# Kernel tuning notes

Hardware: AMD Instinct MI355X
Metric: run time of the kernel (lower is better)

## Reference

```python
import jax, jax.numpy as jnp
from jax import lax

D_MODEL = 1024
BATCH = 8
SEQ = 8192
DEPTH = 4

GRID_W = 64
CTX_LEN = 256
N_MIXERS = 3
N_A_LAYERS = (DEPTH + 2) // 3
N_B_LAYERS = (DEPTH + 1) // 3
N_C_LAYERS = DEPTH // 3

D_FF = 4 * D_MODEL
N_MOD = 6
EPS = 1e-6
ROPE_BASE = 10000.0
Q_BLOCK = 128
NEG_INF = -1e30

MLA_HEADS = 16
MLA_Q_RANK = 256
MLA_KV_RANK = 128
MLA_NOPE = 64
MLA_ROPE = 32
MLA_V = 64

SWA_Q_HEADS = 16
SWA_KV_HEADS = 4
SWA_HEAD_DIM = 64
SWA_WINDOW = 128
SWA_BLOCK = 128

NA_HEADS = 16
NA_HEAD_DIM = 64
NA_ROWS = 8
NA_COLS = 16


def rmsnorm(x, g):
    x32 = x.astype(jnp.float32)
    y = x32 * lax.rsqrt(jnp.mean(x32 * x32, axis=-1, keepdims=True) + EPS)
    return (y * g.astype(jnp.float32)).astype(x.dtype)


def modulate(h, shift, scale):
    return h * (1 + scale) + shift


def axial_rope_angles(n_tokens, rot_dim):
    t = jnp.arange(n_tokens, dtype=jnp.int32)
    row = (t // GRID_W).astype(jnp.float32)
    col = (t % GRID_W).astype(jnp.float32)
    n_freq = rot_dim // 4
    inv_freq = ROPE_BASE ** (-jnp.arange(n_freq, dtype=jnp.float32) / n_freq)
    ang = jnp.concatenate([row[:, None] * inv_freq, col[:, None] * inv_freq], axis=-1)
    return jnp.cos(ang), jnp.sin(ang)


def apply_rope(x, cos, sin):
    x32 = x.astype(jnp.float32).reshape(x.shape[:-1] + (x.shape[-1] // 2, 2))
    x1, x2 = x32[..., 0], x32[..., 1]
    c = cos[None, :, None, :]
    s = sin[None, :, None, :]
    out = jnp.stack([x1 * c - x2 * s, x1 * s + x2 * c], axis=-1)
    return out.reshape(x.shape).astype(x.dtype)


def ctx_attention(q, k, v, scale):
    s = jnp.einsum('bqhd,bkhd->bhqk', q, k, preferred_element_type=jnp.float32) * scale
    p = jax.nn.softmax(s, axis=-1).astype(v.dtype)
    return jnp.einsum('bhqk,bkhd->bqhd', p, v)


def mla_queries(q_lat, qa_g, w_qb, rope):
    b, n, _ = q_lat.shape
    q = (rmsnorm(q_lat, qa_g) @ w_qb).reshape(b, n, MLA_HEADS, MLA_NOPE + MLA_ROPE)
    q_nope, q_pe = q[..., :MLA_NOPE], q[..., MLA_NOPE:]
    if rope is not None:
        q_pe = apply_rope(q_pe, rope[0], rope[1])
    return jnp.concatenate([q_nope, q_pe], axis=-1)


def mla_keys_values(kv_lat, k_pe, kva_g, w_kvb, rope):
    b, n, _ = kv_lat.shape
    kv = (rmsnorm(kv_lat, kva_g) @ w_kvb).reshape(b, n, MLA_HEADS, MLA_NOPE + MLA_V)
    k_nope, v = kv[..., :MLA_NOPE], kv[..., MLA_NOPE:]
    k_pe = k_pe[:, :, None, :]
    if rope is not None:
        k_pe = apply_rope(k_pe, rope[0], rope[1])
    k = jnp.concatenate([k_nope, jnp.broadcast_to(k_pe, k_nope.shape[:-1] + (MLA_ROPE,))], axis=-1)
    return k, v


def mixer_mla(h, hc, w_in, qa_g, w_qb, kva_g, w_kvb, w_o, need_ctx):
    b, n, _ = h.shape
    L = hc.shape[1]
    scale = (MLA_NOPE + MLA_ROPE) ** -0.5
    rope = axial_rope_angles(n, MLA_ROPE)
    q_lat, kv_lat, k_pe = jnp.split(h @ w_in, [MLA_Q_RANK, MLA_Q_RANK + MLA_KV_RANK], axis=-1)
    q = mla_queries(q_lat, qa_g, w_qb, rope)
    k, v = mla_keys_values(kv_lat, k_pe, kva_g, w_kvb, rope)
    if need_ctx:
        qc_lat, kvc_lat, kc_pe = jnp.split(hc @ w_in, [MLA_Q_RANK, MLA_Q_RANK + MLA_KV_RANK], axis=-1)
    else:
        kvc_lat, kc_pe = jnp.split(hc @ w_in[:, MLA_Q_RANK:], [MLA_KV_RANK], axis=-1)
    kc, vc = mla_keys_values(kvc_lat, kc_pe, kva_g, w_kvb, None)
    k_all = jnp.concatenate([kc, k], axis=1)
    v_all = jnp.concatenate([vc, v], axis=1)
    nb = n // Q_BLOCK
    qb = q.reshape(b, nb, Q_BLOCK, MLA_HEADS, MLA_NOPE + MLA_ROPE).transpose(1, 0, 2, 3, 4)

    def block(qi):
        s = jnp.einsum('bqhd,bkhd->bhqk', qi, k_all, preferred_element_type=jnp.float32) * scale
        p = jax.nn.softmax(s, axis=-1).astype(v_all.dtype)
        return jnp.einsum('bhqk,bkhd->bqhd', p, v_all)

    o = lax.map(block, qb)
    y = o.transpose(1, 0, 2, 3, 4).reshape(b, n, MLA_HEADS * MLA_V) @ w_o
    yc = None
    if need_ctx:
        qc = mla_queries(qc_lat, qa_g, w_qb, None)
        yc = ctx_attention(qc, kc, vc, scale).reshape(b, L, MLA_HEADS * MLA_V) @ w_o
    return y, yc


def mixer_swa(h, hc, w_qkv, sink, w_o, need_ctx):
    b, n, _ = h.shape
    L = hc.shape[1]
    grp = SWA_Q_HEADS // SWA_KV_HEADS
    dq = SWA_Q_HEADS * SWA_HEAD_DIM
    dkv = SWA_KV_HEADS * SWA_HEAD_DIM
    scale = SWA_HEAD_DIM ** -0.5
    cos, sin = axial_rope_angles(n, SWA_HEAD_DIM)
    q, k, v = jnp.split(h @ w_qkv, [dq, dq + dkv], axis=-1)
    q = apply_rope(q.reshape(b, n, SWA_Q_HEADS, SWA_HEAD_DIM), cos, sin)
    q = q.reshape(b, n, SWA_KV_HEADS, grp, SWA_HEAD_DIM)
    k = apply_rope(k.reshape(b, n, SWA_KV_HEADS, SWA_HEAD_DIM), cos, sin)
    v = v.reshape(b, n, SWA_KV_HEADS, SWA_HEAD_DIM)
    kc, vc = jnp.split(hc @ w_qkv[:, dq:], [dkv], axis=-1)
    kc = kc.reshape(b, L, SWA_KV_HEADS, SWA_HEAD_DIM)
    vc = vc.reshape(b, L, SWA_KV_HEADS, SWA_HEAD_DIM)
    sink_g = sink.astype(jnp.float32).reshape(SWA_KV_HEADS, grp)
    pad = ((0, 0), (SWA_BLOCK, SWA_BLOCK), (0, 0), (0, 0))
    kp = jnp.pad(k, pad)
    vp = jnp.pad(v, pad)
    n_band = 3 * SWA_BLOCK

    def block(bi):
        start = bi * SWA_BLOCK
        qi = lax.dynamic_slice_in_dim(q, start, SWA_BLOCK, axis=1)
        ki = lax.dynamic_slice_in_dim(kp, start, n_band, axis=1)
        vi = lax.dynamic_slice_in_dim(vp, start, n_band, axis=1)
        qpos = start + jnp.arange(SWA_BLOCK)
        kpos = start - SWA_BLOCK + jnp.arange(n_band)
        valid = (kpos >= 0)[None, :] & (kpos < n)[None, :] & (jnp.abs(qpos[:, None] - kpos[None, :]) <= SWA_WINDOW)
        s_loc = jnp.einsum('bqhgd,bkhd->bhgqk', qi, ki, preferred_element_type=jnp.float32) * scale
        s_loc = jnp.where(valid, s_loc, NEG_INF)
        s_ctx = jnp.einsum('bqhgd,bkhd->bhgqk', qi, kc, preferred_element_type=jnp.float32) * scale
        s_sink = jnp.broadcast_to(sink_g[None, :, :, None, None], s_loc.shape[:-1] + (1,))
        p = jax.nn.softmax(jnp.concatenate([s_loc, s_ctx, s_sink], axis=-1), axis=-1)
        p_loc = p[..., :n_band].astype(v.dtype)
        p_ctx = p[..., n_band:n_band + L].astype(v.dtype)
        return (jnp.einsum('bhgqk,bkhd->bqhgd', p_loc, vi)
                + jnp.einsum('bhgqk,bkhd->bqhgd', p_ctx, vc))

    o = lax.map(block, jnp.arange(n // SWA_BLOCK))
    y = o.transpose(1, 0, 2, 3, 4, 5).reshape(b, n, dq) @ w_o
    yc = None
    if need_ctx:
        qc = (hc @ w_qkv[:, :dq]).reshape(b, L, SWA_KV_HEADS, grp, SWA_HEAD_DIM)
        s = jnp.einsum('bqhgd,bkhd->bhgqk', qc, kc, preferred_element_type=jnp.float32) * scale
        s_sink = jnp.broadcast_to(sink_g[None, :, :, None, None], s.shape[:-1] + (1,))
        p = jax.nn.softmax(jnp.concatenate([s, s_sink], axis=-1), axis=-1)[..., :L].astype(vc.dtype)
        yc = jnp.einsum('bhgqk,bkhd->bqhgd', p, vc).reshape(b, L, dq) @ w_o
    return y, yc


def mixer_na(h, hc, w_qkv, rel_bias, w_o, need_ctx):
    b, n, _ = h.shape
    L = hc.shape[1]
    rows = n // GRID_W
    kh = min(NA_ROWS, rows)
    dm = NA_HEADS * NA_HEAD_DIM
    scale = NA_HEAD_DIM ** -0.5
    q, k, v = jnp.split(h @ w_qkv, [dm, 2 * dm], axis=-1)
    grid = (b, rows, GRID_W, NA_HEADS, NA_HEAD_DIM)
    q, k, v = q.reshape(grid), k.reshape(grid), v.reshape(grid)
    kc, vc = jnp.split(hc @ w_qkv[:, dm:], [dm], axis=-1)
    kc = kc.reshape(b, L, NA_HEADS, NA_HEAD_DIM)
    vc = vc.reshape(b, L, NA_HEADS, NA_HEAD_DIM)
    col = jnp.arange(GRID_W)
    col_start = jnp.clip(col - NA_COLS // 2, 0, GRID_W - NA_COLS)
    col_valid = (col[None, :] >= col_start[:, None]) & (col[None, :] < col_start[:, None] + NA_COLS)
    dc_idx = jnp.clip(col[None, :] - col[:, None] + NA_COLS - 1, 0, 2 * NA_COLS - 2)
    bias_cols = rel_bias.astype(jnp.float32)[:, :, dc_idx]
    bias_cols = jnp.where(col_valid, bias_cols, NEG_INF)

    def row_block(r):
        rs = jnp.clip(r - kh // 2, 0, rows - kh)
        qi = lax.dynamic_index_in_dim(q, r, axis=1, keepdims=False)
        ki = lax.dynamic_slice_in_dim(k, rs, kh, axis=1)
        vi = lax.dynamic_slice_in_dim(v, rs, kh, axis=1)
        dr_idx = rs + jnp.arange(kh) - r + NA_ROWS - 1
        bias = jnp.take(bias_cols, dr_idx, axis=1).transpose(0, 2, 1, 3)
        s_loc = jnp.einsum('bqhd,bjkhd->bhqjk', qi, ki, preferred_element_type=jnp.float32) * scale + bias[None]
        s_loc = s_loc.reshape(b, NA_HEADS, GRID_W, kh * GRID_W)
        s_ctx = jnp.einsum('bqhd,blhd->bhql', qi, kc, preferred_element_type=jnp.float32) * scale
        p = jax.nn.softmax(jnp.concatenate([s_loc, s_ctx], axis=-1), axis=-1)
        p_loc = p[..., :kh * GRID_W].reshape(b, NA_HEADS, GRID_W, kh, GRID_W).astype(v.dtype)
        p_ctx = p[..., kh * GRID_W:].astype(v.dtype)
        return (jnp.einsum('bhqjk,bjkhd->bqhd', p_loc, vi)
                + jnp.einsum('bhql,blhd->bqhd', p_ctx, vc))

    o = lax.map(row_block, jnp.arange(rows))
    y = o.transpose(1, 0, 2, 3, 4).reshape(b, n, dm) @ w_o
    yc = None
    if need_ctx:
        qc = (hc @ w_qkv[:, :dm]).reshape(b, L, NA_HEADS, NA_HEAD_DIM)
        yc = ctx_attention(qc, kc, vc, scale).reshape(b, L, dm) @ w_o
    return y, yc


def sq_relu_mlp(h, w1, w2):
    return jnp.square(jax.nn.relu(h @ w1)) @ w2


def setup_inputs(seed: int = 0) -> dict:
    key = jax.random.key(seed)
    ks = jax.random.split(key, 24)

    def w(k, shape, fan_in, gain=1.0):
        return jax.random.normal(k, shape, jnp.float32) * (gain * fan_in ** -0.5)

    def gn(k, shape):
        return 1.0 + 0.05 * jax.random.normal(k, shape, jnp.float32)

    D = D_MODEL
    return {
# ... rest of the reference not shown
```

## Files before the change

kernel.hip:

```cpp
#include <hip/hip_runtime.h>
#include <hip/hip_cooperative_groups.h>
#include <cstdio>
#include <cstdint>
namespace cg = cooperative_groups;

#define LAS __attribute__((address_space(3)))
typedef unsigned short bf16_t;
typedef short bf16x8 __attribute__((ext_vector_type(8)));
typedef float f32x4 __attribute__((ext_vector_type(4)));
typedef float f32x16 __attribute__((ext_vector_type(16)));
typedef unsigned u32x4 __attribute__((ext_vector_type(4)));
typedef unsigned u32x2 __attribute__((ext_vector_type(2)));

constexpr int NB = 8, SEQ = 8192, DM = 1024, CTX = 256, FF = 4096;
constexpr int ML = NB * SEQ;
constexpr int MC = NB * CTX;
constexpr int MT = ML + MC;
constexpr int KVLEN = CTX + SEQ;
constexpr float EPS = 1e-6f;
constexpr float LOG2E = 1.4426950408889634f;

__device__ __forceinline__ unsigned cvtpk(float lo, float hi) {
    typedef float f2 __attribute__((ext_vector_type(2))); typedef __bf16 b2 __attribute__((ext_vector_type(2)));
    f2 v = {lo, hi}; b2 b = __builtin_convertvector(v, b2); return __builtin_bit_cast(unsigned, b);
}
__device__ __forceinline__ int lane_id() { int l; asm volatile("v_mbcnt_lo_u32_b32 %0, -1, 0\n\tv_mbcnt_hi_u32_b32 %0, -1, %0" : "=v"(l)); return l; }
__device__ __forceinline__ float shfl_xor_l(float v, int mask, int lane) { return __int_as_float(__builtin_amdgcn_ds_bpermute((lane ^ mask) << 2, __float_as_int(v))); }
__device__ __forceinline__ int perm16(int x) { return 8 * ((x >> 2) & 1) + (x & 3) + 4 * (x >> 3); }

namespace pg8 {
constexpr int BM = 256, BK = 64, HALF = 128, HTB = HALF * BK * 2, STAGE_BYTES = 8 * HTB, NXCD = 8, WGM = 8;
__host__ __device__ __forceinline__ int lds_byte(int r, int c) { const int st = (r >> 4) * 2 + (c >> 5), rr = r & 15, cc = c & 31, ob = rr * 64 + cc * 2; return st * 1024 + (ob ^ (((ob >> 9) & 1) << 5)); }
__host__ __device__ __forceinline__ void stage_rc(int b, int& R, int& C) { const int st = b / 1024, sb = b % 1024, swz = sb ^ (((sb >> 9) & 1) << 5); R = (st >> 1) * 16 + swz / 64; C = (st & 1) * 32 + (swz % 64) / 2; }
__host__ __device__ __forceinline__ int perm32(int rho) { const int n = rho >> 4, i = rho & 15; return 8 * (i >> 2) + 4 * n + (i & 3); }

struct Unit { int pm, pn; };
struct Gemm { const bf16_t* A; const bf16_t* Bt; int M, N, K, lda, ldb; };

struct StaticOrder {
    int nM, nN, nwg, G, c;
    __device__ void init(int M, int N, int G_, int c_) { nM = M / BM; nN = N / BM; nwg = nM * nN; G = G_; c = c_; }
    __device__ bool next(int i, Unit& u) const {
        const long L = (long)i * G + c; if (L >= nwg) return false;
        int wgid = (int)L; { const int q = nwg / NXCD, r = nwg % NXCD, xcd = wgid % NXCD, off = wgid / NXCD; wgid = (xcd < r ? xcd * (q + 1) : r * (q + 1) + (xcd - r) * q) + off; }
        const int nig = WGM * nN, gid = wgid / nig, fm = gid * WGM, gsz = (nM - fm) < WGM ? (nM - fm) : WGM;
        u.pm = fm + ((wgid % nig) % gsz); u.pn = (wgid % nig) / gsz; return true;
    }
};

template <class Epi, class Sched, bool ALIGN_EPI>
__device__ __forceinline__ void gemm_phase(LAS unsigned char* lds, const Gemm g, const Sched& S, const Epi& E, int wave_s) {
    int tid_l = wave_s * 64 + lane_id(); asm volatile("" : "+v"(tid_l));
    const int tid = tid_l, wid = __builtin_amdgcn_readfirstlane(tid >> 6), lane = tid & 63, wr = wid >> 2, wc = wid & 3, fr = lane & 15, fq = lane >> 4;
    const int K = g.K, nt = K / BK;
    unsigned voffA[2], voffB[2];
#pragma unroll
    for (int i = 0; i < 2; ++i) { int R, C; stage_rc(tid * 16 + i * 8192, R, C); const int Rb = Epi::PERM ? ((R & ~31) + perm32(R & 31)) : R;
        voffA[i] = (unsigned)(R * g.lda + C) * 2u; voffB[i] = (unsigned)(Rb * g.ldb + C) * 2u; }
    const size_t kstep = (size_t)(BK * 2);
    const size_t hstepA = (size_t)HALF * g.lda * 2, hstepB = (size_t)HALF * g.ldb * 2;
    const size_t tstepA = 2 * hstepA, tstepB = 2 * hstepB;
    const unsigned ldsw = (unsigned)wid * 1024u;
    const int aoff = lds_byte(wr * 64 + fr, fq * 8), boff = lds_byte(wc * 32 + fr, fq * 8);
#define PG8_SA(b, h) (((b) * 2 + (h)) * HTB)
#define PG8_SB(b, h) ((4 + (b) * 2 + (h)) * HTB)
#define PG8_STAGE(bufoff, gbase, voff) do { _Pragma("unroll") for (int _i = 0; _i < 2; ++_i) \
        __builtin_amdgcn_global_load_lds((const unsigned*)((const char*)(gbase) + (voff)[_i]), (LAS unsigned*)(lds + (bufoff) + ldsw + _i * 8192), 16, 0, 0); } while (0)
#define PG8_LDA(dst, b, h) do { _Pragma("unroll") for (int m = 0; m < 4; ++m) _Pragma("unroll") for (int k = 0; k < 2; ++k) dst[m][k] = *(const LAS bf16x8*)(lds + PG8_SA(b, h) + aoff + m * 2048 + k * 1024); } while (0)
#define PG8_LDB(dst, b, h) do { _Pragma("unroll") for (int n = 0; n < 2; ++n) _Pragma("unroll") for (int k = 0; k < 2; ++k) dst[n][k] = *(const LAS bf16x8*)(lds + PG8_SB(b, h) + boff + n * 2048 + k * 1024); } while (0)
#define PG8_MMA(ai, bj, At, Bt) do { __builtin_amdgcn_s_setprio(1); _Pragma("unroll") for (int m = 0; m < 4; ++m) _Pragma("unroll") for (int n = 0; n < 2; ++n) _Pragma("unroll") for (int k = 0; k < 2; ++k) \
        acc[ai][bj][m][n] = __builtin_amdgcn_mfma_f32_16x16x32_bf16(Bt[n][k], At[m][k], acc[ai][bj][m][n], 0, 0, 0); __builtin_amdgcn_s_setprio(0); } while (0)
#define PG8_WAIT_V(n) asm volatile("s_waitcnt vmcnt(" #n ")" ::: "memory")
#define PG8_WAIT_L(n) asm volatile("s_waitcnt lgkmcnt(" #n ")" ::: "memory")
#define PG8_BAR __builtin_amdgcn_s_barrier()
#define PG8_SCHED __builtin_amdgcn_sched_barrier(0)
    Unit cur, nxt; int ui = 0;
    if (!S.next(0, cur)) return;
    f32x4 acc[2][2][4][2];
#pragma unroll
    for (int a = 0; a < 2; ++a)
#pragma unroll
        for (int b = 0; b < 2; ++b)
#pragma unroll
            for (int m = 0; m < 4; ++m)
#pragma unroll
                for (int n = 0; n < 2; ++n) acc[a][b][m][n] = (f32x4){0.f, 0.f, 0.f, 0.f};
    bf16x8 At[4][2], B0[2][2], B1[2][2];
    const char* cA = (const char*)g.A + (size_t)cur.pm * tstepA; const char* cB = (const char*)g.Bt + (size_t)cur.pn * tstepB;
    PG8_STAGE(PG8_SB(0, 0), cB, voffB); PG8_STAGE(PG8_SB(0, 1), cB + hstepB, voffB); PG8_STAGE(PG8_SA(0, 0), cA, voffA); PG8_STAGE(PG8_SA(0, 1), cA + hstepA, voffA);
    if (wr == 1) PG8_BAR;
    PG8_WAIT_V(2); PG8_BAR;
    PG8_STAGE(PG8_SB(1, 0), cB + kstep, voffB); PG8_STAGE(PG8_SA(1, 0), cA + kstep, voffA); PG8_STAGE(PG8_SB(1, 1), cB + hstepB + kstep, voffB);
    PG8_WAIT_V(6); PG8_BAR;
    for (;;) {
        const bool has_next = S.next(ui + 1, nxt);
        const char* nA = has_next ? (const char*)g.A + (size_t)nxt.pm * tstepA : cA; const char* nB = has_next ? (const char*)g.Bt + (size_t)nxt.pn * tstepB : cB;
        for (int t = 0; t < nt; t += 2) {
            const bool last = (t == nt - 2);
            const char* a1 = cA + (size_t)(t + 1) * kstep;
            const char* a2 = last ? nA : cA + (size_t)(t + 2) * kstep; const char* b2 = last ? nB : cB + (size_t)(t + 2) * kstep;
            const char* a3 = a2 + kstep; const char* b3 = b2 + kstep;
            PG8_LDB(B0, 0, 0); PG8_LDB(B1, 0, 1); PG8_SCHED; PG8_LDA(At, 0, 0); PG8_STAGE(PG8_SA(1, 1), a1 + hstepA, voffA);
            PG8_WAIT_V(8); PG8_WAIT_L(0); PG8_BAR; PG8_MMA(0, 0, At, B0); PG8_MMA(0, 1, At, B1); PG8_BAR; PG8_SCHED;
            PG8_LDA(At, 0, 1); PG8_STAGE(PG8_SB(0, 0), b2, voffB); PG8_STAGE(PG8_SB(0, 1), b2 + hstepB, voffB); PG8_STAGE(PG8_SA(0, 0), a2, voffA);
            PG8_WAIT_V(8); PG8_WAIT_L(0); PG8_BAR; PG8_MMA(1, 0, At, B0); PG8_MMA(1, 1, At, B1); PG8_BAR; PG8_SCHED;
            PG8_LDB(B0, 1, 0); PG8_LDB(B1, 1, 1); PG8_SCHED; PG8_LDA(At, 1, 0); PG8_STAGE(PG8_SA(0, 1), a2 + hstepA, voffA);
            PG8_WAIT_V(8); PG8_WAIT_L(0); PG8_BAR; PG8_MMA(0, 0, At, B0); PG8_MMA(0, 1, At, B1); PG8_BAR; PG8_SCHED;
            PG8_LDA(At, 1, 1); PG8_STAGE(PG8_SB(1, 0), b3, voffB); PG8_STAGE(PG8_SB(1, 1), b3 + hstepB, voffB); PG8_STAGE(PG8_SA(1, 0), a3, voffA);
            PG8_WAIT_V(8); PG8_WAIT_L(0); PG8_BAR; PG8_MMA(1, 0, At, B0); PG8_MMA(1, 1, At, B1); PG8_BAR; PG8_SCHED;
        }
        if constexpr (ALIGN_EPI) { if (wr == 0) PG8_BAR; }
        E(acc, cur, wr, wc, fr, fq);
        if (!has_next) break;
#pragma unroll
        for (int a = 0; a < 2; ++a)
#pragma unroll
            for (int b = 0; b < 2; ++b)
#pragma unroll
                for (int m = 0; m < 4; ++m)
#pragma unroll
                    for (int n = 0; n < 2; ++n) acc[a][b][m][n] = (f32x4){0.f, 0.f, 0.f, 0.f};
        cur = nxt; cA = nA; cB = nB; ++ui;
        if constexpr (ALIGN_EPI) { if (wr == 1) PG8_BAR; }
    }
    PG8_WAIT_V(0);
    if constexpr (!ALIGN_EPI) { if (wr == 0) PG8_BAR; }
    PG8_BAR;
#undef PG8_SA
#undef PG8_SB
// ... 111 lines not shown
    }
};

struct EpiResid {
    static constexpr bool PERM = false;
    const float* xin_l; const float* xin_c; float* xout_l; float* xout_c; const float* gate;
    bf16_t* xa; const float* gn; const float* scn; float* ssqn;
    __device__ __forceinline__ void operator()(AccRef acc, const pg8::Unit& u, int wr, int wc, int fr_, int fq_) const {
        int lane_e = lane_id(); asm volatile("" : "+v"(lane_e)); const int fr = lane_e & 15, fq = lane_e >> 4; (void)fr_; (void)fq_;
#pragma unroll
        for (int ai = 0; ai < 2; ++ai)
#pragma unroll
            for (int m = 0; m < 4; ++m) {
                const int row = u.pm * 256 + ai * 128 + wr * 64 + m * 16 + fr;
                const bool isctx = row >= ML;
                const float* xi = isctx ? xin_c + (size_t)(row - ML) * DM : xin_l + (size_t)row * DM;
                float* xo = isctx ? xout_c + (size_t)(row - ML) * DM : xout_l + (size_t)row * DM;
                const int bsel = isctx ? 8 : (row >> 13);
                const float* gp = gate + bsel * 6144;
                float ss = 0.f;
#pragma unroll
                for (int bj = 0; bj < 2; ++bj)
#pragma unroll
                    for (int n = 0; n < 2; ++n) {
                        const int col = u.pn * 256 + bj * 128 + wc * 32 + 16 * n + 4 * fq;
                        const f32x4 x = *(const f32x4*)(xi + col), gv = *(const f32x4*)(gp + col);
                        const f32x4 y = x + gv * acc[ai][bj][m][n];
                        *(f32x4*)(xo + col) = y;
                        if (xa) { const f32x4 g4 = *(const f32x4*)(gn + col), s4 = *(const f32x4*)(scn + bsel * 6144 + col); const f32x4 z = y * g4 * (s4 + 1.f);
                            ss += (y[0] * y[0] + y[1] * y[1]) + (y[2] * y[2] + y[3] * y[3]);
                            u32x2 o; o.x = cvtpk(z[0], z[1]); o.y = cvtpk(z[2], z[3]); *(u32x2*)(xa + (size_t)row * DM + col) = o; }
                    }
                if (xa) { ss += shfl_xor_l(ss, 16, lane_e); ss += shfl_xor_l(ss, 32, lane_e); if (fq == 0) unsafeAtomicAdd(ssqn + row, ss); }
            }
    }
};

struct EpiSqRelu {
    static constexpr bool PERM = true;
    bf16_t* O; int ldc; const float* ssqn; const float* nbias;
    __device__ __forceinline__ void operator()(AccRef acc, const pg8::Unit& u, int wr, int wc, int fr_, int fq_) const {
        int lane_e = lane_id(); asm volatile("" : "+v"(lane_e)); const int fr = lane_e & 15, fq = lane_e >> 4; (void)fr_; (void)fq_;
#pragma unroll
        for (int ai = 0; ai < 2; ++ai)
#pragma unroll
            for (int m = 0; m < 4; ++m) {
                const int row = u.pm * 256 + ai * 128 + wr * 64 + m * 16 + fr;
                const float rs = rsqrtf(ssqn[row] * (1.f / 1024.f) + EPS); const float* nb = nbias + (row >= ML ? 8 : (row >> 13)) * 4096;
#pragma unroll
                for (int bj = 0; bj < 2; ++bj) {
                    const int col = u.pn * 256 + bj * 128 + wc * 32 + 8 * fq;
                    const f32x4 b0 = *(const f32x4*)(nb + col), b1 = *(const f32x4*)(nb + col + 4);
                    float v[8];
#pragma unroll
                    for (int j = 0; j < 4; ++j) { float a = fmaxf(acc[ai][bj][m][0][j] * rs + b0[j], 0.f), c = fmaxf(acc[ai][bj][m][1][j] * rs + b1[j], 0.f); v[j] = a * a; v[4 + j] = c * c; }
                    *(u32x4*)(O + (size_t)row * ldc + col) = pack8(v);
                }
            }
    }
};

constexpr int KP = 208, VP = 144;
constexpr int KT_BYTES = 64 * KP, VT_BYTES = 64 * VP, ABUF = KT_BYTES + VT_BYTES;
constexpr int ATT_BIAS_OFF = 2 * ABUF;
struct AttnP { const bf16_t* Q; const bf16_t* K; const bf16_t* KPE; const bf16_t* VT; bf16_t* O; const float* sink; const float* bias; int nunits; };

// ... 174 lines not shown
                    const bf16x8 v1 = *(const LAS bf16x8*)(vt + (32 + r32) * VP + kk * 32 + hi * 16);
                    o0 = __builtin_amdgcn_mfma_f32_32x32x16_bf16(v0, pk[kk], o0, 0, 0, 0);
                    o1 = __builtin_amdgcn_mfma_f32_32x32x16_bf16(v1, pk[kk], o1, 0, 0, 0);
                }
            }
            if (need_n) { MASK_TILE(pn0, pn1, t + 1); rmn = rowmax32(pn0, pn1); if (!USE_NEGM) rmn -= mref; }
            }
            if (hn) { STOREK(t & 1); STOREV((t + 1) & 1); }
            __syncthreads();
            pc0 = pn0; pc1 = pn1; rmc = rmn; need_c = need_n;
        }
#undef TILE_KPOS
#undef LOADK
#undef LOADV
#undef STOREK
#undef STOREV
#undef NEED
#undef QK_TILE
#undef MASK_TILE
        const float lt = lrun + shfl_xor_l(lrun, 32, lane), inv = 1.f / lt;
        bf16_t* op = P.O + (size_t)(qrow + r32) * DM + hq * 64 + 4 * hi;
#pragma unroll
        for (int g = 0; g < 4; ++g) {
            u32x2 a; a.x = cvtpk(o0[4 * g] * inv, o0[4 * g + 1] * inv); a.y = cvtpk(o0[4 * g + 2] * inv, o0[4 * g + 3] * inv); *(u32x2*)(op + 8 * g) = a;
            u32x2 c; c.x = cvtpk(o1[4 * g] * inv, o1[4 * g + 1] * inv); c.y = cvtpk(o1[4 * g + 2] * inv, o1[4 * g + 3] * inv); *(u32x2*)(op + 32 + 8 * g) = c;
        }
    }
}

constexpr size_t MiB = 1u << 20;
constexpr size_t WS_BAR = 983040  ;
constexpr size_t WS_MOD = 0, WS_SSQ = 1 * MiB, WS_ROPE16 = 3 * MiB, WS_ROPE32 = 4 * MiB, WS_KPE = 6 * MiB, WS_XC = 12 * MiB;
constexpr size_t WS_W1T = 20 * MiB, WS_W2T = 52 * MiB, WS_MLA = 84 * MiB  , WS_SWA = 94 * MiB  , WS_NA = 99 * MiB  ;
constexpr size_t WS_H = 108 * MiB, WS_Q = 240 * MiB, WS_K = 438 * MiB, WS_VT = 570 * MiB, WS_O = 702 * MiB, WS_LAT = 702 * MiB, WS_HID = 240 * MiB, WS_NBIAS = 834 * MiB  , WS_SSQN = 836 * MiB  , WS_END = 840 * MiB;

#define XB_TMO      128
#define XB_XCNT(j)  (256  + 64 * (j))
#define XB_XSUB(j)  (1280 + 64 * (j))
#define XB_XGEN(j)  (2304 + 64 * (j))
#define XB_TOP      3328
#define XB_TOPGEN   3392
#define XCD_BAR_WORDS 3456
#define XB_SPIN_CAP (1u << 18)
__device__ __forceinline__ unsigned xb_ld(unsigned* p)              { return __hip_atomic_load(p, __ATOMIC_RELAXED, __HIP_MEMORY_SCOPE_AGENT); }
__device__ __forceinline__ unsigned xb_add(unsigned* p, unsigned v) { return __hip_atomic_fetch_add(p, v, __ATOMIC_RELAXED, __HIP_MEMORY_SCOPE_AGENT); }
__device__ __forceinline__ unsigned xb_xcc_id() { return (unsigned)__builtin_amdgcn_s_getreg((3 << 11) | 20) & 0xFu; }
#define XB_SPIN(cond, bar) do { unsigned _sp = 0; while (cond) { __builtin_amdgcn_s_sleep(1); \
    if ((++_sp & 255u) == 0u) { if (xb_ld(&(bar)[XB_TMO])) break; if (_sp > XB_SPIN_CAP) { atomicAdd(&(bar)[XB_TMO], 1u); break; } } } } while (0)
struct XcdBarrier { unsigned* bar; unsigned x; volatile LAS unsigned* st; };
__device__ __forceinline__ XcdBarrier xcd_barrier_post(unsigned* bar, volatile LAS unsigned* st, bool t0) {
    XcdBarrier b; b.bar = bar; b.x = xb_xcc_id(); b.st = st;
    if (t0) (void)xb_add(&bar[XB_XCNT(b.x)], 1u);
    return b;
}
__device__ __forceinline__ void xcd_barrier_complete(unsigned* bar, unsigned x, unsigned& nloc, unsigned& nx) {
    const unsigned G = gridDim.x * gridDim.y * gridDim.z;
    unsigned sum, cnt, mine, sp = 0u;
    for (;;) {
        sum = 0u; cnt = 0u; mine = 0u;
#pragma unroll
        for (unsigned j = 0; j < 16; ++j) { const unsigned c = xb_ld(&bar[XB_XCNT(j)]); sum += c; cnt += (c > 0u) ? 1u : 0u; mine = (j == x) ? c : mine; }
        if (sum == G) break;
        __builtin_amdgcn_s_sleep(1);
        if ((++sp & 255u) == 0u) { if (xb_ld(&bar[XB_TMO])) break; if (sp > XB_SPIN_CAP) { atomicAdd(&bar[XB_TMO], 1u); break; } }
    }
    nloc = mine > 0u ? mine : 1u; nx = cnt > 0u ? cnt : 1u;
}
// ... 40 lines not shown
__device__ __forceinline__ void transpose_item(const float* W, int K, int N, bf16_t* WT, const float* g, LAS float* scr, int item, int lane) {
    const int nblk = N / 32, kb = item / nblk, nb = item % nblk, k0 = 64 * kb, n0 = 32 * nb;
#pragma unroll 8
    for (int i = 0; i < 32; ++i) { const int kk = 2 * i + (lane >> 5); float v = W[(size_t)(k0 + kk) * N + n0 + (lane & 31)]; if (g) v *= g[k0 + kk]; scr[kk * 33 + (lane & 31)] = v; }
    asm volatile("s_waitcnt lgkmcnt(0)" ::: "memory");
    const int c = lane & 7;
#pragma unroll
    for (int j = 0; j < 4; ++j) { const int n = (lane >> 3) + 8 * j; const LAS float* s = scr + (8 * c) * 33 + n;
        u32x4 o; o.x = cvtpk(s[0 * 33], s[1 * 33]); o.y = cvtpk(s[2 * 33], s[3 * 33]); o.z = cvtpk(s[4 * 33], s[5 * 33]); o.w = cvtpk(s[6 * 33], s[7 * 33]);
        *(u32x4*)(WT + (size_t)(n0 + n) * K + k0 + 8 * c) = o; }
    asm volatile("s_waitcnt lgkmcnt(0)" ::: "memory");
}

struct Args { const float* in[23]; float* out; unsigned char* ws; };

__device__ __forceinline__ void norm_pass0(const float* xl, const float* xc, const float* g, const float* mod, int sc_off, bf16_t* H, float* ssq, int gw, int NGW) {
    int lane = lane_id(); asm volatile("" : "+v"(lane));
    for (int row = gw; row < MT; row += NGW) {
        const bool isctx = row >= ML;
        const float* xr = isctx ? xc + (size_t)(row - ML) * DM : xl + (size_t)row * DM;
        const float* mp = mod + (isctx ? 8 : (row >> 13)) * 6144;
        f32x4 v[4]; float ss = 0.f;
#pragma unroll
        for (int j = 0; j < 4; ++j) { v[j] = *(const f32x4*)(xr + 4 * lane + 256 * j); ss += (v[j][0] * v[j][0] + v[j][1] * v[j][1]) + (v[j][2] * v[j][2] + v[j][3] * v[j][3]); }
        ss = wave_sum(ss, lane);
        if (lane == 0) ssq[row] = ss;
#pragma unroll
        for (int j = 0; j < 4; ++j) { const int col = 4 * lane + 256 * j;
            const f32x4 gg = *(const f32x4*)(g + col), sc = *(const f32x4*)(mp + sc_off + col);
            const f32x4 y = v[j] * gg * (sc + 1.f);
            u32x2 o; o.x = cvtpk(y[0], y[1]); o.y = cvtpk(y[2], y[3]); *(u32x2*)(H + (size_t)row * DM + col) = o; }
    }
}
__device__ __forceinline__ void nbias_item(LAS unsigned char* lds, const float* W, int N, int n0, const float* mod, int sh_off, float* out, int wave, int lane) {
    LAS float* shl = (LAS float*)(lds + 65536); LAS float* red = (LAS float*)(lds + 102400);
    const int tid = wave * 64 + lane;
    for (int i = tid; i < 9 * 1024; i += 512) shl[i] = mod[(i >> 10) * 6144 + sh_off + (i & 1023)];
    __syncthreads();
    const int n = n0 + lane; const bool ok = n < N;
    const float* Wp = W + (ok ? n : 0);
    float s0 = 0, s1 = 0, s2 = 0, s3 = 0, s4 = 0, s5 = 0, s6 = 0, s7 = 0, s8 = 0;
#pragma unroll 8
    for (int k = wave * 128; k < wave * 128 + 128; ++k) { const float wv = Wp[(size_t)k * N];
        s0 += shl[k] * wv; s1 += shl[1024 + k] * wv; s2 += shl[2048 + k] * wv; s3 += shl[3072 + k] * wv; s4 += shl[4096 + k] * wv;
        s5 += shl[5120 + k] * wv; s6 += shl[6144 + k] * wv; s7 += shl[7168 + k] * wv; s8 += shl[8192 + k] * wv; }
    LAS float* rp = red + wave * 576 + lane;
    rp[0] = s0; rp[64] = s1; rp[128] = s2; rp[192] = s3; rp[256] = s4; rp[320] = s5; rp[384] = s6; rp[448] = s7; rp[512] = s8;
    __syncthreads();
    for (int i = tid; i < 576; i += 512) { float sum = 0.f;
#pragma unroll
        for (int ww = 0; ww < 8; ++ww) sum += red[ww * 576 + i];
        const int b = i >> 6, l = i & 63; if (n0 + l < N) out[b * 4096 + n0 + l] = sum; else if (n0 + l < 4096) out[b * 4096 + n0 + l] = 0.f; }
    __syncthreads();
}

__global__ void __launch_bounds__(512, 2) fwd_megakernel(Args a) {
    extern __shared__ __attribute__((aligned(16))) unsigned char lds_raw[];
    LAS unsigned char* lds = (LAS unsigned char*)lds_raw;
    cg::grid_group grid = cg::this_grid();
    const int wave = __builtin_amdgcn_readfirstlane((int)threadIdx.x >> 6);
    const int G = gridDim.x, bid = blockIdx.x;
    const int vcu = (G % 8 == 0) ? (bid % 8) * (G / 8) + bid / 8 : bid;
    const int gw = vcu * 8 + wave, NGW = G * 8;
    unsigned char* ws = a.ws;
    volatile LAS unsigned* bar_st = (volatile LAS unsigned*)(lds + 131072 + 64);
    if (wave == 0 && lane_id() < 2) bar_st[lane_id()] = 0u;
    __syncthreads();
    XcdBarrier xbar = xcd_barrier_post((unsigned*)(ws + WS_BAR), bar_st, wave == 0 && lane_id() == 0);
#define GRID_BAR() xcd_barrier(xbar, wave == 0 && lane_id() == 0)
    const float* x_in = a.in[0]; const float* c_in = a.in[1]; const float* ctx_in = a.in[2]; const float* cctx_in = a.in[3];
    const float* ada_w = a.in[4]; const float* ada_b = a.in[5]; const float* norm_mix_g = a.in[6]; const float* norm_mlp_g = a.in[7]; const float* norm_out_g = a.in[8];
    float* MOD = (float*)(ws + WS_MOD); float* SSQ = (float*)(ws + WS_SSQ);
    float* ROPE16 = (float*)(ws + WS_ROPE16); float* ROPE32 = (float*)(ws + WS_ROPE32);
    bf16_t* KPE = (bf16_t*)(ws + WS_KPE); float* XC = (float*)(ws + WS_XC);
    bf16_t* H = (bf16_t*)(ws + WS_H); bf16_t* Qb = (bf16_t*)(ws + WS_Q); bf16_t* Kb = (bf16_t*)(ws + WS_K); bf16_t* VTb = (bf16_t*)(ws + WS_VT);
    bf16_t* Ob = (bf16_t*)(ws + WS_O); bf16_t* LAT = (bf16_t*)(ws + WS_LAT); bf16_t* HID = (bf16_t*)(ws + WS_HID);
    float* X = a.out;
    float* NBIAS = (float*)(ws + WS_NBIAS); float* SSQN = (float*)(ws + WS_SSQN);

    {
        const int lane = lane_id(), tid = wave * 64 + lane;
        LAS float* act = (LAS float*)(lds + 65536); LAS float* red = (LAS float*)(lds + 102400);
        for (int i = tid; i < 9 * 1024; i += 512) { const int b = i >> 10, k = i & 1023; const float v = b < 8 ? c_in[b * 1024 + k] : cctx_in[k]; act[i] = v / (1.f + __builtin_amdgcn_exp2f(-v * LOG2E)); }
        __syncthreads();
        for (int it = bid; it < 384; it += G) {
            const int layer = it / 96, n0 = (it % 96) * 64;
            const float* W = ada_w + (size_t)layer * 1024 * 6144 + n0 + lane;
            float s0 = 0, s1 = 0, s2 = 0, s3 = 0, s4 = 0, s5 = 0, s6 = 0, s7 = 0, s8 = 0;
#pragma unroll 8
            for (int k = wave * 128; k < wave * 128 + 128; ++k) { const float wv = W[(size_t)k * 6144];
                s0 += act[k] * wv; s1 += act[1024 + k] * wv; s2 += act[2048 + k] * wv; s3 += act[3072 + k] * wv; s4 += act[4096 + k] * wv;
                s5 += act[5120 + k] * wv; s6 += act[6144 + k] * wv; s7 += act[7168 + k] * wv; s8 += act[8192 + k] * wv; }
            LAS float* rp = red + wave * 576 + lane;
            rp[0] = s0; rp[64] = s1; rp[128] = s2; rp[192] = s3; rp[256] = s4; rp[320] = s5; rp[384] = s6; rp[448] = s7; rp[512] = s8;
            __syncthreads();
            for (int i = tid; i < 576; i += 512) { float s = 0.f;
#pragma unroll
                for (int ww = 0; ww < 8; ++ww) s += red[ww * 576 + i];
                const int b = i >> 6, l = i & 63; MOD[((size_t)layer * 9 + b) * 6144 + n0 + l] = s + ada_b[layer * 6144 + n0 + l]; }
            __syncthreads();
        }
        __syncthreads();
        LAS float* scr = (LAS float*)(lds + wave * 16384);
        int base = 0;
#define TR(Wsrc, K_, N_, dst, gsc) do { const int n_ = ((K_) / 64) * ((N_) / 32); \
            for (int it_ = (gw + NGW - (base % NGW)) % NGW; it_ < n_; it_ += NGW) transpose_item((Wsrc), (K_), (N_), (dst), (gsc), scr, it_, lane); base += n_; } while (0)
        for (int L = 0; L < 4; ++L) {
            TR(a.in[9] + (size_t)L * DM * FF, DM, FF, (bf16_t*)(ws + WS_W1T + (size_t)L * 8 * MiB), (const float*)nullptr);
            TR(a.in[10] + (size_t)L * FF * DM, FF, DM, (bf16_t*)(ws + WS_W2T + (size_t)L * 8 * MiB), (const float*)nullptr);
        }
        for (int j = 0; j < 2; ++j) {
            unsigned char* mb = ws + WS_MLA + (size_t)j * 5 * MiB;
            TR(a.in[11] + (size_t)j * DM * 416, DM, 416, (bf16_t*)mb, (const float*)nullptr);
            TR(a.in[13] + (size_t)j * 256 * 1536, 256, 1536, (bf16_t*)(mb + 1 * MiB), a.in[12] + j * 256);
            TR(a.in[15] + (size_t)j * 128 * 2048, 128, 2048, (bf16_t*)(mb + 1 * MiB + 768 * 1024), a.in[14] + j * 128);
            TR(a.in[16] + (size_t)j * DM * DM, DM, DM, (bf16_t*)(mb + 3 * MiB), (const float*)nullptr);
            u32x4* z = (u32x4*)(mb + (size_t)416 * 1024 * 2);
            for (int i = gw * 64 + lane; i < 96 * 1024 * 2 / 16; i += NGW * 64) z[i] = (u32x4){0u, 0u, 0u, 0u};
        }
        TR(a.in[17], DM, 1536, (bf16_t*)(ws + WS_SWA), (const float*)nullptr);
        TR(a.in[19], DM, DM, (bf16_t*)(ws + WS_SWA + 3 * MiB), (const float*)nullptr);
        TR(a.in[20], DM, 3072, (bf16_t*)(ws + WS_NA), (const float*)nullptr);
        TR(a.in[22], DM, DM, (bf16_t*)(ws + WS_NA + 6 * MiB), (const float*)nullptr);
#undef TR
        for (int i = gw * 64 + lane; i < 8192 * 16; i += NGW * 64) { const int t = i >> 4, p = i & 15; const int f = p & 7; const float pos = (float)(p < 8 ? (t >> 6) : (t & 63));
            const float ang = pos * __builtin_amdgcn_exp2f(-(float)f * (13.287712379549449f / 8.f)); float sn, cs; sincos_red(ang, sn, cs); ROPE16[2 * i] = cs; ROPE16[2 * i + 1] = sn; }
        for (int i = gw * 64 + lane; i < 8192 * 32; i += NGW * 64) { const int t = i >> 5, p = i & 31; const int f = p & 15; const float pos = (float)(p < 16 ? (t >> 6) : (t & 63));
            const float ang = pos * __builtin_amdgcn_exp2f(-(float)f * (13.287712379549449f / 16.f)); float sn, cs; sincos_red(ang, sn, cs); ROPE32[2 * i] = cs; ROPE32[2 * i + 1] = sn; }
        for (int i = gw * 64 + lane; i < 4 * MT; i += NGW * 64) SSQ[i] = 0.f;
        for (int i = gw * 64 + lane; i < 8 * MT; i += NGW * 64) SSQN[i] = 0.f;
    }
    grid.sync();
    {
        const int lane = lane_id();
        for (int it = bid; it < 8 + 24 + 48 + 8 + 256; it += G) {
            int r = it; const float* W; int N, L, which, blk;
            if (r < 8) { W = a.in[11]; N = 416; L = 0; which = 0; blk = r; }
            else if ((r -= 8) < 24) { W = a.in[17]; N = 1536; L = 1; which = 0; blk = r; }
            else if ((r -= 24) < 48) { W = a.in[20]; N = 3072; L = 2; which = 0; blk = r; }
            else if ((r -= 48) < 8) { W = a.in[11] + (size_t)DM * 416; N = 416; L = 3; which = 0; blk = r; }
            else { r -= 8; L = r >> 6; blk = r & 63; W = a.in[9] + (size_t)L * DM * FF; N = FF; which = 1; }
            nbias_item(lds, W, N, blk * 64, MOD + (size_t)L * 9 * 6144, which ? 3072 : 0, NBIAS + (size_t)(L * 2 + which) * 9 * 4096, wave, lane);
        }
        norm_pass0(x_in, ctx_in, norm_mix_g, MOD, 1024, H, SSQN, gw, NGW);
    }
    GRID_BAR();

    for (int L = 0; L < 4; ++L) {
        const int kind = L % 3, jl = L / 3; const bool last = (L == 3);
        const float* modL = MOD + (size_t)L * 9 * 6144;
        const float* xl = (L == 0) ? x_in : X; const float* xc = (L == 0) ? ctx_in : XC;
        const float* ssqn1 = SSQN + (size_t)(2 * L) * MT; const float* nbias1 = NBIAS + (size_t)(L * 2) * 9 * 4096;
        if (kind == 0) {
            unsigned char* mb = ws + WS_MLA + (size_t)jl * 5 * MiB;
            float* ssq_q = SSQ + (size_t)jl * 2 * MT; float* ssq_kv = ssq_q + MT;
            {
                pg8::Gemm g{H, (const bf16_t*)mb, MT, 512, DM, DM, DM}; pg8::StaticOrder S; S.init(MT, 512, G, bid);
                EpiLat E{LAT, ssq_q, ssq_kv, KPE, ROPE16, ssqn1, nbias1};
                pg8::gemm_phase<EpiLat, pg8::StaticOrder, true>(lds, g, S, E, wave);
            }
            GRID_BAR();
            {
                pg8::Gemm g{LAT, (const bf16_t*)(mb + 1 * MiB), MT, 1536, 256, 512, 256}; pg8::StaticOrder S; S.init(MT, 1536, G, bid);
                EpiProj<0> E{Qb, nullptr, nullptr, ROPE16, ssq_q, 0.10206207261596577f * LOG2E, nullptr};
                pg8::gemm_phase<EpiProj<0>, pg8::StaticOrder, true>(lds, g, S, E, wave);
            }
            {
                pg8::Gemm g{LAT + 256, (const bf16_t*)(mb + 1 * MiB + 768 * 1024), MT, 2048, 128, 512, 128}; pg8::StaticOrder S; S.init(MT, 2048, G, bid);
                EpiProj<1> E{nullptr, Kb, VTb, nullptr, ssq_kv, 1.f, nullptr};
                pg8::gemm_phase<EpiProj<1>, pg8::StaticOrder, true>(lds, g, S, E, wave);
            }
        } else if (kind == 1) {
            pg8::Gemm g{H, (const bf16_t*)(ws + WS_SWA), MT, 1536, DM, DM, DM}; pg8::StaticOrder S; S.init(MT, 1536, G, bid);
            EpiProj<2> E{Qb, Kb, VTb, ROPE32, ssqn1, 0.125f * LOG2E, nbias1};
            pg8::gemm_phase<EpiProj<2>, pg8::StaticOrder, true>(lds, g, S, E, wave);
        } else {
            pg8::Gemm g{H, (const bf16_t*)(ws + WS_NA), MT, 3072, DM, DM, DM}; pg8::StaticOrder S; S.init(MT, 3072, G, bid);
            EpiProj<3> E{Qb, Kb, VTb, nullptr, ssqn1, 0.125f * LOG2E, nbias1};
            pg8::gemm_phase<EpiProj<3>, pg8::StaticOrder, true>(lds, g, S, E, wave);
        }
        GRID_BAR();
        {
            AttnP P{Qb, Kb, KPE, VTb, Ob, a.in[18], a.in[21], last ? 4096 : 4096 + 128};
            if (kind == 0) attn_phase<0>(lds, P, vcu, G, wave);
            else if (kind == 1) attn_phase<1>(lds, P, vcu, G, wave);
            else attn_phase<2>(lds, P, vcu, G, wave);
        }
        GRID_BAR();
        const int Mres = last ? ML : MT;
        {
            const bf16_t* wo = (const bf16_t*)(kind == 0 ? ws + WS_MLA + (size_t)jl * 5 * MiB + 3 * MiB : (kind == 1 ? ws + WS_SWA + 3 * MiB : ws + WS_NA + 6 * MiB));
            pg8::Gemm g{Ob, wo, Mres, DM, DM, DM, DM}; pg8::StaticOrder S; S.init(Mres, DM, G, bid);
            EpiResid E{xl, xc, X, XC, modL + 2048, H, norm_mlp_g + L * DM, modL + 4096, SSQN + (size_t)(2 * L + 1) * MT};
            pg8::gemm_phase<EpiResid, pg8::StaticOrder, true>(lds, g, S, E, wave);
        }
        GRID_BAR();
        {
            pg8::Gemm g{H, (const bf16_t*)(ws + WS_W1T + (size_t)L * 8 * MiB), Mres, FF, DM, DM, DM}; pg8::StaticOrder S; S.init(Mres, FF, G, bid);
            EpiSqRelu E{HID, FF, SSQN + (size_t)(2 * L + 1) * MT, NBIAS + (size_t)(L * 2 + 1) * 9 * 4096};
            pg8::gemm_phase<EpiSqRelu, pg8::StaticOrder, true>(lds, g, S, E, wave);
        }
        GRID_BAR();
        {
            pg8::Gemm g{HID, (const bf16_t*)(ws + WS_W2T + (size_t)L * 8 * MiB), Mres, DM, FF, FF, FF}; pg8::StaticOrder S; S.init(Mres, DM, G, bid);
            EpiResid E{X, XC, X, XC, modL + 5120, last ? nullptr : H, norm_mix_g + (L + 1) * DM, MOD + (size_t)(L + 1) * 9 * 6144 + 1024, SSQN + (size_t)(2 * L + 2) * MT};
            pg8::gemm_phase<EpiResid, pg8::StaticOrder, true>(lds, g, S, E, wave);
        }
        GRID_BAR();
    }
    int lane = lane_id(); asm volatile("" : "+v"(lane));
    for (int row = gw; row < ML; row += NGW) {
        float* xr = X + (size_t)row * DM;
        f32x4 v[4]; float ss = 0.f;
#pragma unroll
        for (int j = 0; j < 4; ++j) { v[j] = *(const f32x4*)(xr + 4 * lane + 256 * j); ss += (v[j][0] * v[j][0] + v[j][1] * v[j][1]) + (v[j][2] * v[j][2] + v[j][3] * v[j][3]); }
        const float rstd = rsqrtf(wave_sum(ss, lane) * (1.f / DM) + EPS);
#pragma unroll
        for (int j = 0; j < 4; ++j) { const int col = 4 * lane + 256 * j; const f32x4 gg = *(const f32x4*)(norm_out_g + col); *(f32x4*)(xr + col) = v[j] * rstd * gg; }
    }
}

constexpr int LDS_BYTES = 147456;
extern "C" void kernel_launch(void* const* d_in, const int* in_sizes, int n_in, void* d_out, int out_size, void* d_ws, size_t ws_size, hipStream_t stream) {
    static int grid = 0;
    if (grid == 0) {
        if (n_in != 23 || out_size != ML * DM || ws_size < WS_END) { fprintf(stderr, "kernel_launch: unexpected shapes (n_in %d out %d ws %zu)\n", n_in, out_size, ws_size); grid = -1; return; }
        int dev = 0, cus = 0, per_cu = 0;
        hipGetDevice(&dev); hipDeviceGetAttribute(&cus, hipDeviceAttributeMultiprocessorCount, dev);
        if (hipFuncSetAttribute((const void*)fwd_megakernel, hipFuncAttributeMaxDynamicSharedMemorySize, LDS_BYTES) != hipSuccess) { fprintf(stderr, "kernel_launch: hipFuncSetAttribute failed\n"); grid = -1; return; }
        if (hipOccupancyMaxActiveBlocksPerMultiprocessor(&per_cu, (const void*)fwd_megakernel, 512, LDS_BYTES) != hipSuccess || per_cu < 1) { fprintf(stderr, "kernel_launch: occupancy query gave %d\n", per_cu); per_cu = 1; }
        (void)hipGetLastError();
        grid = cus * per_cu;
    }
    if (grid < 0) return;
    if (hipMemsetAsync((char*)d_ws + WS_BAR, 0, XCD_BAR_WORDS * 4, stream) != hipSuccess) { fprintf(stderr, "kernel_launch: memset of the barrier words failed\n"); return; }
    Args a{};
    for (int i = 0; i < 23; ++i) a.in[i] = (const float*)d_in[i];
    a.out = (float*)d_out; a.ws = (unsigned char*)d_ws;
    void* args[] = {&a};
    hipError_t e = hipLaunchCooperativeKernel((const void*)fwd_megakernel, dim3(grid), dim3(512), args, LDS_BYTES, stream);
    if (e != hipSuccess) fprintf(stderr, "cooperative launch failed: %s (grid %d)\n", hipGetErrorString(e), grid);
// ... 2 lines not shown
```

Measured before the change: 15.12 ms.

## Split-K the context-row residual GEMMs with partial buffers and a separate reduce-norm pass

The context rows (the last 2048 of M) of the Wo and W2 residual GEMMs are pulled out of the main tile schedule. They are computed as split-K units, 8 chunks each, that write fp32 partials to a new workspace region. A new norm_ctx pass then sums the partials, applies the gated residual to XC, computes the RMS statistics and writes the modulated bf16 input for the next GEMM. The aim is to spread the small context work across more workgroups and balance the tail of the GEMM phases. The cost is extra grid barriers, a 64 MiB partial buffer and additional global traffic, plus an initial copy of ctx into XC.

```diff
diff --git a/kernel.hip b/kernel.hip
--- a/kernel.hip
+++ b/kernel.hip
@@ -34,7 +34,7 @@
 __host__ __device__ __forceinline__ void stage_rc(int b, int& R, int& C) { const int st = b / 1024, sb = b % 1024, swz = sb ^ (((sb >> 9) & 1) << 5); R = (st >> 1) * 16 + swz / 64; C = (st & 1) * 32 + (swz % 64) / 2; }
 __host__ __device__ __forceinline__ int perm32(int rho) { const int n = rho >> 4, i = rho & 15; return 8 * (i >> 2) + 4 * n + (i & 3); }
 
-struct Unit { int pm, pn; };
+struct Unit { int pm, pn, koff; };
 struct Gemm { const bf16_t* A; const bf16_t* Bt; int M, N, K, lda, ldb; };
 
 struct StaticOrder {
@@ -44,8 +44,13 @@
         const long L = (long)i * G + c; if (L >= nwg) return false;
         int wgid = (int)L; { const int q = nwg / NXCD, r = nwg % NXCD, xcd = wgid % NXCD, off = wgid / NXCD; wgid = (xcd < r ? xcd * (q + 1) : r * (q + 1) + (xcd - r) * q) + off; }
         const int nig = WGM * nN, gid = wgid / nig, fm = gid * WGM, gsz = (nM - fm) < WGM ? (nM - fm) : WGM;
-        u.pm = fm + ((wgid % nig) % gsz); u.pn = (wgid % nig) / gsz; return true;
-    }
+        u.pm = fm + ((wgid % nig) % gsz); u.pn = (wgid % nig) / gsz; u.koff = 0; return true;
+    }
+};
+
+struct CtxSplitOrder {
+    int c, G, kchunk;
+    __device__ bool next(int i, Unit& u) const { const int L = i * G + c; if (L >= 256) return false; u.pm = 256 + (L >> 5); u.pn = (L >> 3) & 3; u.koff = (L & 7) * kchunk; return true; }
 };
 
 template <class Epi, class Sched, bool ALIGN_EPI>
@@ -86,7 +91,7 @@
 #pragma unroll
                 for (int n = 0; n < 2; ++n) acc[a][b][m][n] = (f32x4){0.f, 0.f, 0.f, 0.f};
     bf16x8 At[4][2], B0[2][2], B1[2][2];
-    const char* cA = (const char*)g.A + (size_t)cur.pm * tstepA; const char* cB = (const char*)g.Bt + (size_t)cur.pn * tstepB;
+    const char* cA = (const char*)g.A + (size_t)cur.pm * tstepA + (size_t)cur.koff * 2; const char* cB = (const char*)g.Bt + (size_t)cur.pn * tstepB + (size_t)cur.koff * 2;
     PG8_STAGE(PG8_SB(0, 0), cB, voffB); PG8_STAGE(PG8_SB(0, 1), cB + hstepB, voffB); PG8_STAGE(PG8_SA(0, 0), cA, voffA); PG8_STAGE(PG8_SA(0, 1), cA + hstepA, voffA);
     if (wr == 1) PG8_BAR;
     PG8_WAIT_V(2); PG8_BAR;
@@ -94,7 +99,7 @@
     PG8_WAIT_V(6); PG8_BAR;
     for (;;) {
         const bool has_next = S.next(ui + 1, nxt);
-        const char* nA = has_next ? (const char*)g.A + (size_t)nxt.pm * tstepA : cA; const char* nB = has_next ? (const char*)g.Bt + (size_t)nxt.pn * tstepB : cB;
+        const char* nA = has_next ? (const char*)g.A + (size_t)nxt.pm * tstepA + (size_t)nxt.koff * 2 : cA; const char* nB = has_next ? (const char*)g.Bt + (size_t)nxt.pn * tstepB + (size_t)nxt.koff * 2 : cB;
         for (int t = 0; t < nt; t += 2) {
             const bool last = (t == nt - 2);
             const char* a1 = cA + (size_t)(t + 1) * kstep;
@@ -272,6 +277,29 @@
                             u32x2 o; o.x = cvtpk(z[0], z[1]); o.y = cvtpk(z[2], z[3]); *(u32x2*)(xa + (size_t)row * DM + col) = o; }
                     }
                 if (xa) { ss += shfl_xor_l(ss, 16, lane_e); ss += shfl_xor_l(ss, 32, lane_e); if (fq == 0) unsafeAtomicAdd(ssqn + row, ss); }
+            }
+    }
+};
+
+struct EpiCtxPartial {
+    static constexpr bool PERM = false;
+    float* part; int kchunk;
+    __device__ __forceinline__ void operator()(AccRef acc, const pg8::Unit& u, int wr, int wc, int fr_, int fq_) const {
+        int lane_e = lane_id(); asm volatile("" : "+v"(lane_e)); const int fr = lane_e & 15, fq = lane_e >> 4; (void)fr_; (void)fq_;
+        float* pb = part + (size_t)(u.koff / kchunk) * MC * DM;
+#pragma unroll
+        for (int ai = 0; ai < 2; ++ai)
+#pragma unroll
+            for (int m = 0; m < 4; ++m) {
+                const int row = u.pm * 256 + ai * 128 + wr * 64 + m * 16 + fr - ML;
+                float* xr = pb + (size_t)row * DM;
+#pragma unroll
+                for (int bj = 0; bj < 2; ++bj)
+#pragma unroll
+                    for (int n = 0; n < 2; ++n) {
+                        const int col = u.pn * 256 + bj * 128 + wc * 32 + 16 * n + 4 * fq;
+                        *(f32x4*)(xr + col) = acc[ai][bj][m][n];
+                    }
             }
     }
 };
@@ -512,7 +540,7 @@
 constexpr size_t WS_BAR = 983040  ;
 constexpr size_t WS_MOD = 0, WS_SSQ = 1 * MiB, WS_ROPE16 = 3 * MiB, WS_ROPE32 = 4 * MiB, WS_KPE = 6 * MiB, WS_XC = 12 * MiB;
 constexpr size_t WS_W1T = 20 * MiB, WS_W2T = 52 * MiB, WS_MLA = 84 * MiB  , WS_SWA = 94 * MiB  , WS_NA = 99 * MiB  ;
-constexpr size_t WS_H = 108 * MiB, WS_Q = 240 * MiB, WS_K = 438 * MiB, WS_VT = 570 * MiB, WS_O = 702 * MiB, WS_LAT = 702 * MiB, WS_HID = 240 * MiB, WS_NBIAS = 834 * MiB  , WS_SSQN = 836 * MiB  , WS_END = 840 * MiB;
+constexpr size_t WS_H = 108 * MiB, WS_Q = 240 * MiB, WS_K = 438 * MiB, WS_VT = 570 * MiB, WS_O = 702 * MiB, WS_LAT = 702 * MiB, WS_HID = 240 * MiB, WS_NBIAS = 834 * MiB  , WS_SSQN = 836 * MiB  , WS_PART = 840 * MiB  , WS_END = 904 * MiB;
 
 #define XB_TMO      128
 #define XB_XCNT(j)  (256  + 64 * (j))
@@ -619,6 +647,28 @@
             u32x2 o; o.x = cvtpk(y[0], y[1]); o.y = cvtpk(y[2], y[3]); *(u32x2*)(H + (size_t)row * DM + col) = o; }
     }
 }
+__device__ __forceinline__ void norm_ctx(float* xc, const float* part, const float* gate8, const float* g, const float* sc, bf16_t* Hc, float* ssqc, int gw, int NGW) {
+    int lane = lane_id(); asm volatile("" : "+v"(lane));
+    for (int row = gw; row < MC; row += NGW) {
+        float* xr = xc + (size_t)row * DM;
+        f32x4 v[4]; float ss = 0.f;
+#pragma unroll
+        for (int j = 0; j < 4; ++j) { const int col = 4 * lane + 256 * j;
+            f32x4 p = *(const f32x4*)(part + (size_t)row * DM + col);
+#pragma unroll
+            for (int kc = 1; kc < 8; ++kc) p += *(const f32x4*)(part + ((size_t)kc * MC + row) * DM + col);
+            v[j] = *(const f32x4*)(xr + col) + *(const f32x4*)(gate8 + col) * p;
+            *(f32x4*)(xr + col) = v[j];
+            ss += (v[j][0] * v[j][0] + v[j][1] * v[j][1]) + (v[j][2] * v[j][2] + v[j][3] * v[j][3]); }
+        ss = wave_sum(ss, lane);
+        if (lane == 0) ssqc[row] = ss;
+#pragma unroll
+        for (int j = 0; j < 4; ++j) { const int col = 4 * lane + 256 * j;
+            const f32x4 gg = *(const f32x4*)(g + col), s4 = *(const f32x4*)(sc + col);
+            const f32x4 y = v[j] * gg * (s4 + 1.f);
+            u32x2 o; o.x = cvtpk(y[0], y[1]); o.y = cvtpk(y[2], y[3]); *(u32x2*)(Hc + (size_t)row * DM + col) = o; }
+    }
+}
 __device__ __forceinline__ void nbias_item(LAS unsigned char* lds, const float* W, int N, int n0, const float* mod, int sh_off, float* out, int wave, int lane) {
     LAS float* shl = (LAS float*)(lds + 65536); LAS float* red = (LAS float*)(lds + 102400);
     const int tid = wave * 64 + lane;
@@ -663,7 +713,7 @@
     bf16_t* H = (bf16_t*)(ws + WS_H); bf16_t* Qb = (bf16_t*)(ws + WS_Q); bf16_t* Kb = (bf16_t*)(ws + WS_K); bf16_t* VTb = (bf16_t*)(ws + WS_VT);
     bf16_t* Ob = (bf16_t*)(ws + WS_O); bf16_t* LAT = (bf16_t*)(ws + WS_LAT); bf16_t* HID = (bf16_t*)(ws + WS_HID);
     float* X = a.out;
-    float* NBIAS = (float*)(ws + WS_NBIAS); float* SSQN = (float*)(ws + WS_SSQN);
+    float* NBIAS = (float*)(ws + WS_NBIAS); float* SSQN = (float*)(ws + WS_SSQN); float* PART = (float*)(ws + WS_PART);
 
     {
         const int lane = lane_id(), tid = wave * 64 + lane;
@@ -730,6 +780,7 @@
             nbias_item(lds, W, N, blk * 64, MOD + (size_t)L * 9 * 6144, which ? 3072 : 0, NBIAS + (size_t)(L * 2 + which) * 9 * 4096, wave, lane);
         }
         norm_pass0(x_in, ctx_in, norm_mix_g, MOD, 1024, H, SSQN, gw, NGW);
+        for (int i = gw * 64 + lane; i < MC * DM / 4; i += NGW * 64) ((f32x4*)XC)[i] = ((const f32x4*)ctx_in)[i];
     }
     GRID_BAR();
 
@@ -777,11 +828,19 @@
         const int Mres = last ? ML : MT;
         {
             const bf16_t* wo = (const bf16_t*)(kind == 0 ? ws + WS_MLA + (size_t)jl * 5 * MiB + 3 * MiB : (kind == 1 ? ws + WS_SWA + 3 * MiB : ws + WS_NA + 6 * MiB));
-            pg8::Gemm g{Ob, wo, Mres, DM, DM, DM, DM}; pg8::StaticOrder S; S.init(Mres, DM, G, bid);
-            EpiResid E{xl, xc, X, XC, modL + 2048, H, norm_mlp_g + L * DM, modL + 4096, SSQN + (size_t)(2 * L + 1) * MT};
-            pg8::gemm_phase<EpiResid, pg8::StaticOrder, true>(lds, g, S, E, wave);
+            {
+                pg8::Gemm g{Ob, wo, ML, DM, DM, DM, DM}; pg8::StaticOrder S; S.init(ML, DM, G, bid);
+                EpiResid E{xl, XC, X, XC, modL + 2048, H, norm_mlp_g + L * DM, modL + 4096, SSQN + (size_t)(2 * L + 1) * MT};
+                pg8::gemm_phase<EpiResid, pg8::StaticOrder, true>(lds, g, S, E, wave);
+            }
+            if (!last) {
+                pg8::Gemm g{Ob, wo, MT, DM, 128, DM, DM}; pg8::CtxSplitOrder S{bid, G, 128};
+                EpiCtxPartial E{PART, 128};
+                pg8::gemm_phase<EpiCtxPartial, pg8::CtxSplitOrder, true>(lds, g, S, E, wave);
+            }
         }
         GRID_BAR();
+        if (!last) { norm_ctx(XC, PART, modL + 2048 + 8 * 6144, norm_mlp_g + L * DM, modL + 8 * 6144 + 4096, H + (size_t)ML * DM, SSQN + (size_t)(2 * L + 1) * MT + ML, gw, NGW); GRID_BAR(); }
         {
             pg8::Gemm g{H, (const bf16_t*)(ws + WS_W1T + (size_t)L * 8 * MiB), Mres, FF, DM, DM, DM}; pg8::StaticOrder S; S.init(Mres, FF, G, bid);
             EpiSqRelu E{HID, FF, SSQN + (size_t)(2 * L + 1) * MT, NBIAS + (size_t)(L * 2 + 1) * 9 * 4096};
@@ -789,11 +848,20 @@
         }
         GRID_BAR();
         {
-            pg8::Gemm g{HID, (const bf16_t*)(ws + WS_W2T + (size_t)L * 8 * MiB), Mres, DM, FF, FF, FF}; pg8::StaticOrder S; S.init(Mres, DM, G, bid);
-            EpiResid E{X, XC, X, XC, modL + 5120, last ? nullptr : H, norm_mix_g + (L + 1) * DM, MOD + (size_t)(L + 1) * 9 * 6144 + 1024, SSQN + (size_t)(2 * L + 2) * MT};
-            pg8::gemm_phase<EpiResid, pg8::StaticOrder, true>(lds, g, S, E, wave);
+            const bf16_t* w2t = (const bf16_t*)(ws + WS_W2T + (size_t)L * 8 * MiB);
+            {
+                pg8::Gemm g{HID, w2t, ML, DM, FF, FF, FF}; pg8::StaticOrder S; S.init(ML, DM, G, bid);
+                EpiResid E{X, XC, X, XC, modL + 5120, last ? nullptr : H, norm_mix_g + (L + 1) * DM, MOD + (size_t)(L + 1) * 9 * 6144 + 1024, SSQN + (size_t)(2 * L + 2) * MT};
+                pg8::gemm_phase<EpiResid, pg8::StaticOrder, true>(lds, g, S, E, wave);
+            }
+            if (!last) {
+                pg8::Gemm g{HID, w2t, MT, DM, 512, FF, FF}; pg8::CtxSplitOrder S{bid, G, 512};
+                EpiCtxPartial E{PART, 512};
+                pg8::gemm_phase<EpiCtxPartial, pg8::CtxSplitOrder, true>(lds, g, S, E, wave);
+            }
         }
         GRID_BAR();
+        if (!last) { norm_ctx(XC, PART, modL + 5120 + 8 * 6144, norm_mix_g + (L + 1) * DM, MOD + (size_t)(L + 1) * 9 * 6144 + 8 * 6144 + 1024, H + (size_t)ML * DM, SSQN + (size_t)(2 * L + 2) * MT + ML, gw, NGW); GRID_BAR(); }
     }
     int lane = lane_id(); asm volatile("" : "+v"(lane));
     for (int row = gw; row < ML; row += NGW) {
```

Measured after the change: 14.99 ms. Within noise of the previous version (-0.9%).
